# Kernel tuning notes

Measured on AMD Instinct MI355X. Metric: run time of the kernel, lower is better.

Reference implementation:

```python
import jax, jax.numpy as jnp
from jax import lax

D_MODEL = 1024
BATCH = 2
SEQ = 8192
DEPTH = 4
DEC_BATCH = 32
DEC_SEQ = 1
PAST_LEN = 8192
PAGE_SIZE = 128

N_A_LAYERS = DEPTH // 2
N_B_LAYERS = DEPTH - N_A_LAYERS
POOL_WINDOWS = (2, 4, 8, 16)
N_POOL_GROUPS = len(POOL_WINDOWS)
POOL_GROUP = D_MODEL // N_POOL_GROUPS
POOL_BUF = max(POOL_WINDOWS) - 1
HEAD_DIM = 64
N_HEADS = D_MODEL // HEAD_DIM
N_KV_HEADS = 4
GQ = N_HEADS // N_KV_HEADS
ROT_DIM = HEAD_DIM // 4
ROPE_THETA = 500000.0
SEL_BLOCK = 64
N_SEL = 16
WINDOW = 512
CMP_HIDDEN = 128
N_KV_SLOTS = 4
Q_BLOCK = 64
FORCE_SCORE = 1.0e4
D_FF = -(-(8 * D_MODEL) // (3 * 256)) * 256
EPS = 1e-6


def rmsnorm(x, g):
    xf = x.astype(jnp.float32)
    y = xf * lax.rsqrt(jnp.mean(xf * xf, axis=-1, keepdims=True) + EPS)
    return (y * g.astype(jnp.float32)).astype(x.dtype)


def rope_partial(x, pos):
    half = ROT_DIM // 2
    inv = jnp.power(jnp.float32(ROPE_THETA), -jnp.arange(half, dtype=jnp.float32) * 2.0 / ROT_DIM)
    ang = pos.astype(jnp.float32)[:, None] * inv[None, :]
    cos = jnp.cos(ang)[:, None, :].astype(x.dtype)
    sin = jnp.sin(ang)[:, None, :].astype(x.dtype)
    x1 = x[..., :half]
    x2 = x[..., half:ROT_DIM]
    return jnp.concatenate([x1 * cos - x2 * sin, x2 * cos + x1 * sin, x[..., ROT_DIM:]], axis=-1)


def adaln(x, c, w, b, g):
    mod = (c @ w + b)[:, None, :]
    shift, scale, gate = jnp.split(mod, 3, axis=-1)
    return rmsnorm(x, g) * (1 + scale) + shift, gate


def swiglu(h, w_gu, w_down):
    g, u = jnp.split(h @ w_gu, 2, axis=-1)
    return (jax.nn.silu(g) * u) @ w_down


def masked_softmax(s, mask):
    s = jnp.where(mask, s.astype(jnp.float32), -1e30)
    m = jnp.max(s, axis=-1, keepdims=True)
    p = jnp.where(mask, jnp.exp(s - m), 0.0)
    return p / jnp.maximum(jnp.sum(p, axis=-1, keepdims=True), 1e-30)


def pool_mix(h, prefix, pos0, w_grp, scale):
    B, T, D = h.shape
    full = jnp.concatenate([prefix, h], axis=1).astype(jnp.float32)
    cs = jnp.concatenate([jnp.zeros((B, 1, D), jnp.float32), jnp.cumsum(full, axis=1)], axis=1)
    pos = pos0 + jnp.arange(T)
    hi = cs[:, POOL_BUF + 1:POOL_BUF + 1 + T]
    means = []
    for g, w in enumerate(POOL_WINDOWS):
        ch = slice(g * POOL_GROUP, (g + 1) * POOL_GROUP)
        lo = cs[:, POOL_BUF + 1 - w:POOL_BUF + 1 - w + T, ch]
        cnt = jnp.minimum(w, pos + 1).astype(jnp.float32)[None, :, None]
        means.append((hi[:, :, ch] - lo) / cnt)
    pooled = (jnp.concatenate(means, axis=-1) - h.astype(jnp.float32)).reshape(B, T, N_POOL_GROUPS, POOL_GROUP)
    y = jnp.einsum('btgc,gcd->btgd', pooled, w_grp.astype(jnp.float32)).reshape(B, T, D)
    return (y * scale.astype(jnp.float32)).astype(h.dtype)


def compress_blocks(rows, pe, w1, w2):
    B, nb = rows.shape[:2]
    z = (rows + pe[:, None, :]).transpose(0, 1, 3, 2, 4).reshape(B, nb, N_KV_HEADS, SEL_BLOCK * HEAD_DIM)
    return jax.nn.gelu(z @ w1) @ w2


def shared_kv(x, c, pos, kv_prefix, win_prefix, win_keep, p):
    B, T, _ = x.shape
    mod = (c @ p['ada_kv_w'] + p['ada_kv_b'])[:, None, :]
    shift, scale = jnp.split(mod, 2, axis=-1)
    h = rmsnorm(x, p['norm_kv']) * (1 + scale) + shift
    proj = (h @ p['w_kv']).reshape(B, T, 6, N_KV_HEADS, HEAD_DIM)
    k_sel = rope_partial(rmsnorm(proj[:, :, 2], p['k_norm'][1]), pos)
    k_win = rope_partial(rmsnorm(proj[:, :, 4], p['k_norm'][2]), pos)
    rows_new = jnp.stack([proj[:, :, 0], proj[:, :, 1], k_sel, proj[:, :, 3]], axis=2)
    win_full = jnp.concatenate([win_prefix, jnp.stack([k_win, proj[:, :, 5]], axis=2)], axis=1)
    rows = jnp.concatenate([kv_prefix, rows_new], axis=1)
    L = rows.shape[1]
    nb = -(-L // SEL_BLOCK)
    rows = jnp.pad(rows, ((0, 0), (0, nb * SEL_BLOCK - L), (0, 0), (0, 0), (0, 0)))
    blocks = rows.reshape(B, nb, SEL_BLOCK, N_KV_SLOTS, N_KV_HEADS, HEAD_DIM)
    kc = compress_blocks(blocks[:, :, :, 0], p['cmp_pe'][0], p['cmp_w1'][0], p['cmp_w2'][0])
    kc = rope_partial(rmsnorm(kc, p['k_norm'][0]), (jnp.arange(nb) + 1) * SEL_BLOCK - 1)
    vc = compress_blocks(blocks[:, :, :, 1], p['cmp_pe'][1], p['cmp_w1'][1], p['cmp_w2'][1])
    ksb = blocks[:, :, :, 2].transpose(0, 3, 1, 2, 4)
    vsb = blocks[:, :, :, 3].transpose(0, 3, 1, 2, 4)
    return rows_new, win_full[:, -win_keep:], kc, vc, ksb, vsb, win_full[:, :, 0], win_full[:, :, 1]


def nsa_attention(q, gates, kc, vc, ksb, vsb, kw, vw, q_start):
    B, T = q.shape[:2]
    nb = kc.shape[1]
    n_sel = min(N_SEL, nb)
    qb = Q_BLOCK if T % Q_BLOCK == 0 else T
    sm = HEAD_DIM ** -0.5
    blk = jnp.arange(nb)
    blk_end = (blk + 1) * SEL_BLOCK - 1
    b_idx = jnp.arange(B)[:, None, None, None]
    h_idx = jnp.arange(N_KV_HEADS)[None, :, None, None]

    def one_block(i):
        t0 = i * qb
        qq = lax.dynamic_slice_in_dim(q, t0, qb, axis=1).reshape(B, qb, N_KV_HEADS, GQ, HEAD_DIM)
        gg = lax.dynamic_slice_in_dim(gates, t0, qb, axis=1).reshape(B, qb, N_KV_HEADS, GQ, 3)
        pos = q_start + t0 + jnp.arange(qb)
        s_c = jnp.einsum('bqkgd,bnkd->bkgqn', qq, kc) * sm
        p_c = masked_softmax(s_c, blk_end[None, :] <= pos[:, None])
        o_c = jnp.einsum('bkgqn,bnkd->bqkgd', p_c.astype(vc.dtype), vc)
        cur = pos // SEL_BLOCK
        forced = (blk[None, :] == 0) | (blk[None, :] == cur[:, None]) | (blk[None, :] == cur[:, None] - 1)
        imp = jnp.sum(p_c, axis=2)
        imp = jnp.where(forced, FORCE_SCORE, jnp.where(blk[None, :] > cur[:, None], -1.0, imp))
        _, idx = lax.top_k(imp, n_sel)
        k_g = ksb[b_idx, h_idx, idx]
        v_g = vsb[b_idx, h_idx, idx]
        s_s = jnp.einsum('bqkgd,bkqnsd->bkgqns', qq, k_g) * sm
        key_pos = idx[..., None] * SEL_BLOCK + jnp.arange(SEL_BLOCK)
        mask_s = (key_pos <= pos[:, None, None]).reshape(B, N_KV_HEADS, 1, qb, n_sel * SEL_BLOCK)
        p_s = masked_softmax(s_s.reshape(B, N_KV_HEADS, GQ, qb, n_sel * SEL_BLOCK), mask_s)
        o_s = jnp.einsum('bkgqm,bkqmd->bqkgd', p_s.astype(v_g.dtype),
                         v_g.reshape(B, N_KV_HEADS, qb, n_sel * SEL_BLOCK, HEAD_DIM))
        kk = lax.dynamic_slice_in_dim(kw, t0, WINDOW + qb, axis=1)
        vv = lax.dynamic_slice_in_dim(vw, t0, WINDOW + qb, axis=1)
        wpos = q_start - WINDOW + t0 + jnp.arange(WINDOW + qb)
        dist = pos[:, None] - wpos[None, :]
        mask_w = (wpos[None, :] >= 0) & (dist >= 0) & (dist < WINDOW)
        s_w = jnp.einsum('bqkgd,bmkd->bkgqm', qq, kk) * sm
        p_w = masked_softmax(s_w, mask_w)
        o_w = jnp.einsum('bkgqm,bmkd->bqkgd', p_w.astype(vv.dtype), vv)
        o = gg[..., 0:1] * o_c + gg[..., 1:2] * o_s + gg[..., 2:3] * o_w
        return o.astype(q.dtype).reshape(B, qb, N_HEADS * HEAD_DIM)

    out = lax.map(one_block, jnp.arange(T // qb))
    return out.transpose(1, 0, 2, 3).reshape(B, T, N_HEADS * HEAD_DIM)


def forward_group(x, c, q_start, pool_prefix, kv_prefix, win_prefix, win_keep, p):
    B, T, _ = x.shape
    pos = q_start + jnp.arange(T)
    hq = N_HEADS * HEAD_DIM
    new_pool = []
    for l in range(DEPTH):
        if l < N_A_LAYERS:
            h, gate = adaln(x, c, p['ada_w'][l, 0], p['ada_b'][l, 0], p['norm_mix'][l])
            x = x + gate * pool_mix(h, pool_prefix[l], q_start, p['pool_w'][l], p['pool_scale'][l])
            new_pool.append(jnp.concatenate([pool_prefix[l], h], axis=1)[:, -POOL_BUF:])
        else:
            if l == N_A_LAYERS:
                rows_new, win_state, kc, vc, ksb, vsb, kw, vw = shared_kv(x, c, pos, kv_prefix, win_prefix, win_keep, p)
            j = l - N_A_LAYERS
            h, gate = adaln(x, c, p['ada_w'][l, 0], p['ada_b'][l, 0], p['norm_mix'][l])
            qg = h @ p['w_qg'][j]
            q = rope_partial(rmsnorm(qg[..., :hq].reshape(B, T, N_HEADS, HEAD_DIM), p['q_norm'][j]), pos)
            gates = jax.nn.sigmoid(qg[..., hq:]).reshape(B, T, N_HEADS, 3)
            o = nsa_attention(q, gates, kc, vc, ksb, vsb, kw, vw, q_start)
            x = x + gate * (o @ p['w_o'][j])
        h, gate = adaln(x, c, p['ada_w'][l, 1], p['ada_b'][l, 1], p['norm_ffn'][l])
        x = x + gate * swiglu(h, p['w_gate_up'][l], p['w_down'][l])
    return x, rows_new, win_state, jnp.stack(new_pool)


def setup_inputs(seed: int = 0) -> dict:
    key = jax.random.key(seed)
    ks = jax.random.split(key, 32)
    f32 = jnp.float32
    D = D_MODEL
    n_pages = PAST_LEN // PAGE_SIZE
    n_used = DEC_BATCH * n_pages
    n_phys = n_used + max(1, n_used // 4)
    w_buf = min(WINDOW, PAST_LEN)
    hq = N_HEADS * HEAD_DIM

    def nrm(k, shape, s=1.0):
        return jax.random.normal(k, shape, f32) * s

    def gain(k, shape):
        return 1.0 + 0.05 * jax.random.normal(k, shape, f32)

    page_table = jax.random.permutation(ks[5], n_phys)[:n_used].reshape(DEC_BATCH, n_pages).astype(jnp.int32)
    return {
        'x_prompt': nrm(ks[0], (BATCH, SEQ, D)),
        'x_sample': nrm(ks[1], (DEC_BATCH, DEC_SEQ, D)),
        'cache_kv': nrm(ks[2], (n_phys, PAGE_SIZE, N_KV_SLOTS, N_KV_HEADS, HEAD_DIM)),
        'state_kv_win': nrm(ks[3], (DEC_BATCH, w_buf, 2, N_KV_HEADS, HEAD_DIM)),
        'state_pool': nrm(ks[4], (N_A_LAYERS, DEC_BATCH, POOL_BUF, D)),
        'page_table': page_table,
        'c_prompt': nrm(ks[6], (BATCH, D)),
        'c_sample': nrm(ks[7], (DEC_BATCH, D)),
        'ada_w': nrm(ks[8], (DEPTH, 2, D, 3 * D), 0.3 * D ** -0.5),
        'ada_b': nrm(ks[9], (DEPTH, 2, 3 * D), 0.02),
        'norm_mix': gain(ks[10], (DEPTH, D)),
        'norm_ffn': gain(ks[11], (DEPTH, D)),
        'pool_w': nrm(ks[12], (N_A_LAYERS, N_POOL_GROUPS, POOL_GROUP, POOL_GROUP), POOL_GROUP ** -0.5),
        'pool_scale': gain(ks[13], (N_A_LAYERS, D)),
        'ada_kv_w': nrm(ks[14], (D, 2 * D), 0.3 * D ** -0.5),
        'ada_kv_b': nrm(ks[15], (2 * D,), 0.02),
        'norm_kv': gain(ks[16], (D,)),
        'w_kv': nrm(ks[17], (D, 6 * N_KV_HEADS * HEAD_DIM), D ** -0.5),
        'k_norm': gain(ks[18], (3, HEAD_DIM)),
        'cmp_pe': nrm(ks[19], (2, SEL_BLOCK, HEAD_DIM), 0.1),
# ... rest of the reference not shown
```

## Files before the change

### kernel.hip

```cpp
#include <hip/hip_runtime.h>
#include <cstdio>
#include <cstdint>
#include <hip/hip_bf16.h>
#include <cmath>

#ifndef MK_PER_PHASE
#define MK_PER_PHASE 0
#endif

constexpr int D = 1024, SEQ = 8192, NBP = 2, NBS = 32, MP = NBP * SEQ  , MR = MP + NBS  , MPAD = 16640  ;
constexpr int DFF = 2816, NGU = 2 * DFF, NKV = 1536, NQG = 1072, NQGP = 1280, NADA = 8 * 3072 + 2048  ;
constexpr int NBLK = 128, NBATCH = NBP + NBS  , NBLKT = NBATCH * NBLK  ;
constexpr float EPS = 1e-6f;
constexpr float C2 = 0.125f * 1.4426950408889634f;

constexpr size_t O_Y = 0, O_KV = (size_t)MR * 1024, O_WINP = O_KV + (size_t)MR * 1024, O_WINS = O_WINP + (size_t)2 * 512 * 512, O_POOLP = O_WINS + (size_t)32 * 512 * 512,
                 O_POOLS = O_POOLP + (size_t)2 * 2 * 15 * 1024, O_END = O_POOLS + (size_t)2 * 32 * 15 * 1024;
static_assert(O_END == 43577344, "output size");

constexpr size_t MiB = 1u << 20;
constexpr size_t WS_CTL = 0, CTL_ZERO_BYTES = 1 * MiB;
constexpr size_t WS_MODS = 1 * MiB, WS_CB = 8 * MiB, WS_ROPE = 9 * MiB, WS_BIASPE = 10 * MiB;
constexpr size_t WS_ADAT = 16 * MiB, WS_WGU = 68 * MiB, WS_WDN = 112 * MiB, WS_WKV = 134 * MiB, WS_WQG = 137 * MiB, WS_WO = 142 * MiB, WS_POOLW = 146 * MiB, WS_W1T = 147 * MiB;
constexpr size_t WS_XN = 160 * MiB, WS_XN2 = 193 * MiB, WS_H0 = 226 * MiB, WS_H = 291 * MiB, WS_RAWKV = 381 * MiB, WS_RAWQ = 479 * MiB, WS_KVB = 561 * MiB, WS_WINB = 594 * MiB,
// ... 176 lines not shown
struct EpiSwiglu {
    static constexpr bool PERM = true;
    bf16_t* H; int ldh;
    __device__ __forceinline__ void operator()(const f32x4 (&acc)[2][2][4][2], const Unit& u, int wr, int wc, int fr, int fq) const {
        const int row0 = u.pm * BM + wr * 64 + fr, col0 = u.pn * HALF + wc * 32 + 8 * fq;
#pragma unroll
        for (int ai = 0; ai < 2; ++ai)
#pragma unroll
            for (int m = 0; m < 4; ++m) { bf16_t* rowp = H + (size_t)(row0 + ai * HALF + m * 16) * ldh + col0;
                const f32x4 g0 = acc[ai][0][m][0], g1 = acc[ai][0][m][1], u0 = acc[ai][1][m][0], u1 = acc[ai][1][m][1];
                u32x4 w; w.x = cvt_pk_bf16(silu_f(g0[0]) * u0[0], silu_f(g0[1]) * u0[1]); w.y = cvt_pk_bf16(silu_f(g0[2]) * u0[2], silu_f(g0[3]) * u0[3]);
                w.z = cvt_pk_bf16(silu_f(g1[0]) * u1[0], silu_f(g1[1]) * u1[1]); w.w = cvt_pk_bf16(silu_f(g1[2]) * u1[2], silu_f(g1[3]) * u1[3]);
                *(u32x4*)rowp = w; }
    }
};
}

#define XB_TMO      128
#define XB_XCNT(j)  (256  + 64 * (j))
#define XB_XSUB(j)  (1280 + 64 * (j))
#define XB_XGEN(j)  (2304 + 64 * (j))
#define XB_TOP      3328
#define XB_TOPGEN   3392
#define XCD_BAR_WORDS 3456
#define XB_SPIN_CAP (1u << 18)
__device__ __forceinline__ unsigned xb_ld(unsigned* p)              { return __hip_atomic_load(p, __ATOMIC_RELAXED, __HIP_MEMORY_SCOPE_AGENT); }
__device__ __forceinline__ unsigned xb_add(unsigned* p, unsigned v) { return __hip_atomic_fetch_add(p, v, __ATOMIC_RELAXED, __HIP_MEMORY_SCOPE_AGENT); }
__device__ __forceinline__ unsigned xb_xcc_id() { return (unsigned)__builtin_amdgcn_s_getreg((3 << 11) | 20) & 0xFu; }
#define XB_SPIN(cond, bar) do { unsigned _sp = 0; while (cond) { __builtin_amdgcn_s_sleep(1); \
    if ((++_sp & 255u) == 0u) { if (xb_ld(&(bar)[XB_TMO])) break; if (_sp > XB_SPIN_CAP) { atomicAdd(&(bar)[XB_TMO], 1u); break; } } } } while (0)
// ... 50 lines not shown
struct Ctx {
    LAS unsigned char* lds; int tid, lane, wave, vcu, G, gw, NGW;
    float* out; unsigned char* ws;
};

__device__ __forceinline__ Ctx fresh(const Ctx& F) { Ctx C = F; GAS float* go = (GAS float*)F.out; GAS unsigned char* gw_ = (GAS unsigned char*)F.ws;
    asm volatile("" : "+v"(C.tid), "+s"(C.wave), "+s"(C.vcu), "+s"(C.G), "+s"(go), "+s"(gw_)); C.lane = C.tid & 63; C.gw = C.vcu * 8 + C.wave; C.NGW = C.G * 8;
    C.out = (float*)go; C.ws = (unsigned char*)gw_;
    return C; }
__device__ __forceinline__ unsigned char* uni_ptr(const void* p) { const unsigned long long v = (unsigned long long)p; unsigned lo = __builtin_amdgcn_readfirstlane((unsigned)v), hi = __builtin_amdgcn_readfirstlane((unsigned)(v >> 32));
    asm volatile("" : "+s"(lo), "+s"(hi)); return (unsigned char*)(GAS unsigned char*)(((unsigned long long)hi << 32) | lo); }
__device__ __forceinline__ const void* kin(int i) { const char __attribute__((address_space(4)))* kp = (const char __attribute__((address_space(4)))*)__builtin_amdgcn_kernarg_segment_ptr(); asm volatile("" : "+s"(kp));
    const GAS void* p = *(const GAS void* const __attribute__((address_space(4)))*)(kp + 8 * i); return (const void*)p; }
__device__ __forceinline__ void tr_item(const float* W, int N, int K, bf16* WT, int kb, int n0, int drow0, LAS float* scr, int lane) {
    const int k0 = 64 * kb, nn = n0 + (lane & 31); const bool ok = nn < N;
#pragma unroll 8
    for (int i = 0; i < 32; ++i) { const int kk = 2 * i + (lane >> 5); scr[kk * 33 + (lane & 31)] = ok ? W[(size_t)(k0 + kk) * N + nn] : 0.f; }
    LDS_WAIT(); asm volatile("" ::: "memory");
    const int c = lane & 7;
#pragma unroll
    for (int j = 0; j < 4; ++j) { const int n = (lane >> 3) + 8 * j; const LAS float* s = scr + (8 * c) * 33 + n;
        v4u o; o.x = pk2(s[0 * 33], s[1 * 33]); o.y = pk2(s[2 * 33], s[3 * 33]); o.z = pk2(s[4 * 33], s[5 * 33]); o.w = pk2(s[6 * 33], s[7 * 33]);
        *(GAS v4u*)(WT + (size_t)(drow0 + n) * K + k0 + 8 * c) = o; }
    LDS_WAIT(); asm volatile("" ::: "memory");
}
__device__ __forceinline__ void tr_job(const float* W, int N, int K, bf16* WT, int it, int mode, LAS float* scr, int lane) {
    const int nblk = (N + 31) / 32, kb = it / nblk, n0 = 32 * (it % nblk);
    int drow0 = n0;
    if (mode == 1) drow0 = (n0 < DFF) ? 256 * (n0 / 128) + (n0 % 128) : 256 * ((n0 - DFF) / 128) + 128 + ((n0 - DFF) % 128);
    tr_item(W, N, K, WT, kb, n0, drow0, scr, lane);
}
__device__ __forceinline__ void p0_prologue(Ctx& F) {
    LAS float* scr = (LAS float*)(F.lds + F.wave * 16384);
    constexpr int I_ADA = 16 * 96, I_ADAKV = 16 * 64, I_GU = 16 * 176, I_DN = 44 * 32, I_KV = 16 * 48, I_QG = 16 * 34, I_WO = 16 * 32, I_PW = 4 * 8, I_W1 = 64 * 4;
    constexpr int NIT = 8 * I_ADA + I_ADAKV + 4 * I_GU + 4 * I_DN + I_KV + 2 * I_QG + 2 * I_WO + 8 * I_PW + 2 * I_W1;
    for (int it = F.gw; it < NIT; it += F.NGW) {
        int r = it;
        if (r < 8 * I_ADA) { const int s = r / I_ADA; tr_job(((const float*)kin(8)) + (size_t)s * 1024 * 3072, 3072, 1024, ((bf16*)(F.ws + WS_ADAT)) + (size_t)s * 3072 * 1024, r % I_ADA, 0, scr, F.lane); continue; } r -= 8 * I_ADA;
        if (r < I_ADAKV) { tr_job(((const float*)kin(14)), 2048, 1024, ((bf16*)(F.ws + WS_ADAT)) + (size_t)24576 * 1024, r, 0, scr, F.lane); continue; } r -= I_ADAKV;
        if (r < 4 * I_GU) { const int s = r / I_GU; tr_job(((const float*)kin(25)) + (size_t)s * 1024 * NGU, NGU, 1024, ((bf16*)(F.ws + WS_WGU)) + (size_t)s * NGU * 1024, r % I_GU, 1, scr, F.lane); continue; } r -= 4 * I_GU;
        if (r < 4 * I_DN) { const int s = r / I_DN; tr_job(((const float*)kin(26)) + (size_t)s * DFF * 1024, 1024, DFF, ((bf16*)(F.ws + WS_WDN)) + (size_t)s * 1024 * DFF, r % I_DN, 0, scr, F.lane); continue; } r -= 4 * I_DN;
        if (r < I_KV) { tr_job(((const float*)kin(17)), NKV, 1024, ((bf16*)(F.ws + WS_WKV)), r, 0, scr, F.lane); continue; } r -= I_KV;
        if (r < 2 * I_QG) { const int s = r / I_QG; tr_job(((const float*)kin(22)) + (size_t)s * 1024 * NQG, NQG, 1024, ((bf16*)(F.ws + WS_WQG)) + (size_t)s * NQGP * 1024, r % I_QG, 0, scr, F.lane); continue; } r -= 2 * I_QG;
        if (r < 2 * I_WO) { const int s = r / I_WO; tr_job(((const float*)kin(24)) + (size_t)s * 1024 * 1024, 1024, 1024, ((bf16*)(F.ws + WS_WO)) + (size_t)s * 1024 * 1024, r % I_WO, 0, scr, F.lane); continue; } r -= 2 * I_WO;
        if (r < 8 * I_PW) { const int s = r / I_PW; tr_job(((const float*)kin(12)) + (size_t)s * 256 * 256, 256, 256, ((bf16*)(F.ws + WS_POOLW)) + (size_t)s * 256 * 256, r % I_PW, 0, scr, F.lane); continue; } r -= 8 * I_PW;
        { const int s = r / I_W1; tr_job(((const float*)kin(20)) + (size_t)s * 4096 * 128, 128, 4096, ((bf16*)(F.ws + WS_W1T)) + (size_t)s * 128 * 4096, r % I_W1, 0, scr, F.lane); }
    }
    for (int r = F.gw; r < 256; r += F.NGW) {
        const float* src = r < 2 ? ((const float*)kin(6)) + (size_t)r * D : (r < NBATCH ? ((const float*)kin(7)) + (size_t)(r - 2) * D : nullptr);
        unsigned long long* o8 = (unsigned long long*)(((bf16*)(F.ws + WS_CB)) + (size_t)r * D) + F.lane;
#pragma unroll
        for (int j = 0; j < 4; ++j) { f32x4 v = src ? ((const f32x4*)src)[F.lane + 64 * j] : (f32x4){0.f, 0.f, 0.f, 0.f}; o8[64 * j] = (unsigned long long)pk2(v.x, v.y) | ((unsigned long long)pk2(v.z, v.w) << 32); }
    }
    for (int r = F.gw; r < 2 * (NQGP - 1088); r += F.NGW) { const int s = r / (NQGP - 1088), rr = 1088 + r % (NQGP - 1088);
        unsigned long long* o8 = (unsigned long long*)(((bf16*)(F.ws + WS_WQG)) + ((size_t)s * NQGP + rr) * D) + F.lane;
#pragma unroll
        for (int j = 0; j < 4; ++j) o8[64 * j] = 0ull; }
    const int gt = F.gw * 64 + F.lane, NGT = F.NGW * 64;
// ... 22 lines not shown
    return rsqrtf(wave_sum(s) * (1.f / D) + EPS); }
__device__ __forceinline__ void load_mod(const float* mods, int bi, int off, const float* gain, int lane, f32x4 (&A)[4], f32x4 (&S)[4]) {
    const float* mp = mods + (size_t)bi * NADA + off;
#pragma unroll
    for (int j = 0; j < 4; ++j) { const f32x4 g = ((const f32x4*)gain)[lane + 64 * j], sc = ((const f32x4*)(mp + 1024))[lane + 64 * j]; A[j] = g * (sc + 1.f); S[j] = ((const f32x4*)mp)[lane + 64 * j]; }
}
__device__ __forceinline__ void store_row_bf16(bf16* p, int lane, const f32x4 (&v)[4]) {
    unsigned long long* o8 = (unsigned long long*)p + lane;
#pragma unroll
    for (int j = 0; j < 4; ++j) o8[64 * j] = (unsigned long long)pk2(v[j].x, v[j].y) | ((unsigned long long)pk2(v[j].z, v[j].w) << 32);
}
__device__ __forceinline__ void pass_h(Ctx& F, int l, const float* xlo, const float* xhi) {
    const int off = (l * 2 + 0) * 3072; const float* gain = ((const float*)kin(10)) + l * D;
    for (int ch = F.gw; ch < MP / 8; ch += F.NGW) {
        const int b = ch >> 10; f32x4 A[4], S[4]; load_mod(((float*)(F.ws + WS_MODS)), b, off, gain, F.lane, A, S);
        for (int r = 0; r < 8; ++r) { const int row = ch * 8 + r, t = row & (SEQ - 1); f32x4 v[4]; load_row(xrow(xlo, xhi, row), F.lane, v); const float rs = row_rstd(v);
#pragma unroll
            for (int j = 0; j < 4; ++j) { v[j] = v[j] * rs * A[j] + S[j]; ((f32x4*)(((float*)(F.ws + WS_H0)) + (size_t)row * D))[F.lane + 64 * j] = v[j]; }
            if (t >= SEQ - 15) { float* po = F.out + O_POOLP + ((size_t)(l * 2 + b) * 15 + (t - (SEQ - 15))) * D;
#pragma unroll
                for (int j = 0; j < 4; ++j) ((f32x4*)po)[F.lane + 64 * j] = v[j]; } }
    }
    for (int s = F.gw; s < NBS; s += F.NGW) {
        const int row = MP + s; f32x4 A[4], S[4], v[4]; load_mod(((float*)(F.ws + WS_MODS)), 2 + s, off, gain, F.lane, A, S); load_row(xrow(xlo, xhi, row), F.lane, v); const float rs = row_rstd(v);
        const float* sp = ((const float*)kin(4)) + ((size_t)(l * 32 + s) * 15) * D; float* po = F.out + O_POOLS + ((size_t)(l * 32 + s) * 15) * D; f32x4 pl[4];
#pragma unroll
        for (int j = 0; j < 4; ++j) { v[j] = v[j] * rs * A[j] + S[j]; const int w = 2 << j; f32x4 sum = v[j];
            for (int k = 1; k < w; ++k) sum += ((const f32x4*)(sp + (size_t)(15 - k) * D))[F.lane + 64 * j];
            pl[j] = sum * (1.f / (float)w) - v[j]; ((f32x4*)(po + (size_t)14 * D))[F.lane + 64 * j] = v[j]; }
        store_row_bf16(((bf16*)(F.ws + WS_XN2)) + (size_t)row * D, F.lane, pl);
        for (int i = 0; i < 14; ++i)
#pragma unroll
            for (int j = 0; j < 4; ++j) ((f32x4*)(po + (size_t)i * D))[F.lane + 64 * j] = ((const f32x4*)(sp + (size_t)(i + 1) * D))[F.lane + 64 * j];
    }
}
__device__ __forceinline__ void pass_pool(Ctx& F) {
    for (int ch = F.gw; ch < MP / 8; ch += F.NGW) {
        const int row0 = ch * 8, t0 = row0 & (SEQ - 1); f32x4 Sw[4];
#pragma unroll
        for (int j = 0; j < 4; ++j) { const int w = 2 << j; Sw[j] = (f32x4){0.f, 0.f, 0.f, 0.f};
            for (int k = 1; k < w; ++k) if (t0 - k >= 0) Sw[j] += ((const f32x4*)(((float*)(F.ws + WS_H0)) + (size_t)(row0 - k) * D))[F.lane + 64 * j]; }
        for (int r = 0; r < 8; ++r) { const int row = row0 + r, t = t0 + r; f32x4 h[4], pl[4]; load_row(((float*)(F.ws + WS_H0)) + (size_t)row * D, F.lane, h);
#pragma unroll
            for (int j = 0; j < 4; ++j) { const int w = 2 << j; Sw[j] += h[j]; const int cnt = (t + 1) < w ? (t + 1) : w; pl[j] = Sw[j] * (1.f / (float)cnt) - h[j];
                if (t - w + 1 >= 0) Sw[j] -= ((const f32x4*)(((float*)(F.ws + WS_H0)) + (size_t)(row - w + 1) * D))[F.lane + 64 * j]; }
            store_row_bf16(((bf16*)(F.ws + WS_XN2)) + (size_t)row * D, F.lane, pl); }
    }
}
__device__ __forceinline__ void pass_norm(Ctx& F, const float* xlo, const float* xhi, const float* gain1, int off1, bf16* out1, const float* gain2, int off2, bf16* out2) {
    for (int ch = F.gw; ch < (MR + 7) / 8; ch += F.NGW) {
        const int row0 = ch * 8; const bool uni = row0 < MP; f32x4 A1[4], S1[4], A2[4], S2[4];
        if (uni) { load_mod(((float*)(F.ws + WS_MODS)), row0 >> 13, off1, gain1, F.lane, A1, S1); if (out2) load_mod(((float*)(F.ws + WS_MODS)), row0 >> 13, off2, gain2, F.lane, A2, S2); }
        for (int r = 0; r < 8; ++r) { const int row = row0 + r; if (row >= MR) break;
            if (!uni) { load_mod(((float*)(F.ws + WS_MODS)), bidx_of(row), off1, gain1, F.lane, A1, S1); if (out2) load_mod(((float*)(F.ws + WS_MODS)), bidx_of(row), off2, gain2, F.lane, A2, S2); }
            f32x4 v[4], o[4]; load_row(xrow(xlo, xhi, row), F.lane, v); const float rs = row_rstd(v);
#pragma unroll
            for (int j = 0; j < 4; ++j) o[j] = v[j] * rs * A1[j] + S1[j];
            store_row_bf16(out1 + (size_t)row * D, F.lane, o);
            if (out2) {
#pragma unroll
                for (int j = 0; j < 4; ++j) o[j] = v[j] * rs * A2[j] + S2[j];
                store_row_bf16(out2 + (size_t)row * D, F.lane, o); } }
    }
}
__device__ __forceinline__ float rope_lane(float v, int lane, const float* ropep  ) {
    const float other = __shfl_xor(v, 8);
    if (lane < 16) { const f32x2 cs = ((const f32x2*)ropep)[lane & 7]; v = (lane < 8) ? v * cs.x - other * cs.y : v * cs.x + other * cs.y; }
    return v;
}
__device__ __forceinline__ void pass_kvpost(Ctx& F) {
    const int lane = F.lane; const float kn1 = ((const float*)kin(18))[64 + lane], kn2 = ((const float*)kin(18))[128 + lane];
    for (int row = F.gw; row < MR; row += F.NGW) {
        const int pos = row < MP ? (row & (SEQ - 1)) : SEQ; const float* rp = ((float*)(F.ws + WS_ROPE)) + (size_t)pos * 16; const float* raw = ((float*)(F.ws + WS_RAWKV)) + (size_t)row * NKV;
        float* kvo = F.out + O_KV + (size_t)row * 1024; bf16* kvb = ((bf16*)(F.ws + WS_KVB)) + (size_t)row * 1024; bf16* wb = ((bf16*)(F.ws + WS_WINB)) + (size_t)row * 512;
        float* wo = nullptr;
        if (row < MP) { if (pos >= SEQ - 512) wo = F.out + O_WINP + ((size_t)(row >> 13) * 512 + (pos - (SEQ - 512))) * 512; } else wo = F.out + O_WINS + ((size_t)(row - MP) * 512 + 511) * 512;
#pragma unroll 4
        for (int hh = 0; hh < 24; ++hh) { const int slot = hh >> 2, kvh = hh & 3; float v = raw[hh * 64 + lane];
            if (slot == 2 || slot == 4) { const float ss = wave_sum(v * v); v = v * rsqrtf(ss * (1.f / 64.f) + EPS) * (slot == 2 ? kn1 : kn2); v = rope_lane(v, lane, rp); }
            if (slot < 4) { kvo[slot * 256 + kvh * 64 + lane] = v; kvb[slot * 256 + kvh * 64 + lane] = (bf16)f2bf(v); }
            else { wb[(slot - 4) * 256 + kvh * 64 + lane] = (bf16)f2bf(v); if (wo) wo[(slot - 4) * 256 + kvh * 64 + lane] = v; } }
    }
}
__device__ __forceinline__ void pass_qpost(Ctx& F, int j) {
    const int lane = F.lane; const float qn = ((const float*)kin(23))[j * 64 + lane];
    for (int row = F.gw; row < MR; row += F.NGW) {
        const int pos = row < MP ? (row & (SEQ - 1)) : SEQ; const float* rp = ((float*)(F.ws + WS_ROPE)) + (size_t)pos * 16; const float* raw = ((float*)(F.ws + WS_RAWQ)) + (size_t)row * NQGP; bf16* qb = ((bf16*)(F.ws + WS_QB)) + (size_t)row * D;
#pragma unroll 4
        for (int h = 0; h < 16; ++h) { float v = raw[h * 64 + lane]; const float ss = wave_sum(v * v); v = v * rsqrtf(ss * (1.f / 64.f) + EPS) * qn; v = rope_lane(v, lane, rp); qb[h * 64 + lane] = (bf16)f2bf(v * C2); }
        if (lane < 48) { const float g = raw[1024 + lane]; ((float*)(F.ws + WS_GATES))[(size_t)row * 48 + lane] = __builtin_amdgcn_rcpf(1.f + __builtin_amdgcn_exp2f(-1.4426950408889634f * g)); }
    }
}


__device__ __forceinline__ void skinny_res(Ctx& F, const bf16* As, int lda, int a_grp_off, const bf16* Bt, int ldb, int K, const float* in_hi, float* out_hi, const float* mods, int gate_off, const float* cscale) {
    if (F.vcu >= 64) return;
    const int lane = F.lane, w = F.wave, n = lane & 15, kq = lane >> 4, c0 = 16 * F.vcu;
    const bf16* ap = As + (size_t)n * lda + (c0 >> 8) * a_grp_off + 8 * kq; const bf16* bp = Bt + (size_t)(c0 + n) * ldb + 8 * kq;
    const int kper = K >> 3; f32x4 acc0 = {0.f, 0.f, 0.f, 0.f}, acc1 = {0.f, 0.f, 0.f, 0.f};
    for (int k = w * kper; k < (w + 1) * kper; k += 32) {
        const bf16x8 a0 = *(const bf16x8*)(ap + k), a1 = *(const bf16x8*)(ap + (size_t)16 * lda + k), bb = *(const bf16x8*)(bp + k);
        acc0 = __builtin_amdgcn_mfma_f32_16x16x32_bf16(a0, bb, acc0, 0, 0, 0); acc1 = __builtin_amdgcn_mfma_f32_16x16x32_bf16(a1, bb, acc1, 0, 0, 0); }
    LAS f32x4* red = (LAS f32x4*)F.lds;
    red[(w * 2 + 0) * 64 + lane] = acc0; red[(w * 2 + 1) * 64 + lane] = acc1;
    __syncthreads();
    if (w < 2) { f32x4 a = red[w * 64 + lane];
#pragma unroll
        for (int ww = 1; ww < 8; ++ww) a += red[(ww * 2 + w) * 64 + lane];
        const int col = c0 + n; const float cs = cscale ? cscale[col] : 1.f;
// ... 519 lines not shown
                cnt += __shfl_xor(cnt, 8); cnt += __shfl_xor(cnt, 16); cnt += __shfl_xor(cnt, 32);
                if (cnt >= 13) T = c; }
        }
        v4u wd;
#pragma unroll
        for (int kt = 0; kt < 4; ++kt) { unsigned wv = 0u;
#pragma unroll
            for (int r = 0; r < 16; ++r) { const int cr = crow16(r, hi), j = 32 * kt + cr; bool sel;
                if (i >= 16) sel = (j == 0) || (j == i) || (j == i - 1) || (j >= 1 && j <= i - 2 && __float_as_uint(p[kt][r]) >= T); else sel = j <= i;
                wv |= sel ? (1u << cr) : 0u; }
            wv |= (unsigned)__shfl_xor((int)wv, 32); wd[kt] = wv; }
        if (g == 0 && hi == 0) SELM[(size_t)(b * 4 + kvh) * SEQ + t] = wd;
    }
}

constexpr int NPHASES = 33;
__global__ void __launch_bounds__(512, 2) mk_fwd(Args args) {
    extern __shared__ __attribute__((aligned(16))) unsigned char lds_raw[];
    Ctx F;
    F.lds = (LAS unsigned char*)lds_raw; F.tid = threadIdx.x; F.lane = F.tid & 63; F.wave = __builtin_amdgcn_readfirstlane(F.tid >> 6);
    F.G = gridDim.x; { const int bx = blockIdx.x; F.vcu = (F.G % 8 == 0) ? (bx % 8) * (F.G / 8) + bx / 8 : bx; }
    F.gw = F.vcu * 8 + F.wave; F.NGW = F.G * 8;
    F.out = args.out; F.ws = args.ws; unsigned char* ws = args.ws;
    volatile LAS unsigned* MISC = (volatile LAS unsigned*)(F.lds + MISC_OFF);
    for (int u = F.tid; u < (LDS_BYTES - RING_BYTES) / 4; u += 512) ((LAS unsigned*)(F.lds + RING_BYTES))[u] = 0u;
    __syncthreads();
    unsigned* ctl = (unsigned*)(ws + WS_CTL);
    XcdBarrier bar; bar.bar = ctl + CW_BAR; bar.x = 0; bar.st = nullptr;
    const int lo = args.ph_lo, hi = args.ph_hi;
    if (hi - lo > 1) bar = xcd_barrier_post(ctl + CW_BAR, MISC + 8);
    int ph = 0;
// ... 8 lines not shown
    PH_BEGIN p0_prologue(F); PH_CLOSE;
    PH_BEGIN pg8::Gemm g{WSB(WS_CB), WSB(WS_ADAT), D, D, D, 0}; pg8::StaticOrder S; S.init(256, NADA, F.G, bxi); pg8::EpiF32 E{WSF(WS_MODS), NADA, 64, (const float*)kin(9), (const float*)kin(15), 8 * 3072};
        pg8::gemm_phase(F.lds, g, S, E); PH_CLOSE;
    for (int l = 0; l < 4; ++l) {
        if (l < 2) {
            PH_BEGIN pass_h(F, l, XLO, XHI); PH_CLOSE;
            PH_BEGIN pass_pool(F); PH_CLOSE;
            PH_BEGIN pg8::Gemm g{WSB(WS_XN2), WSB(WS_POOLW) + (size_t)l * 1024 * 256, D, 256, 256, 256}; pg8::StaticOrder S; S.init(MP, D, F.G, bxi);
                pg8::EpiRes E{XLO, XHI, X, WSF(WS_MODS), (l * 2 + 0) * 3072 + 2048, (const float*)kin(13) + l * D}; pg8::gemm_phase(F.lds, g, S, E);
                skinny_res(F, WSB(WS_XN2) + (size_t)MP * D, D, 256, WSB(WS_POOLW) + (size_t)l * 1024 * 256, 256, 256, XHI, X + (size_t)MP * D, WSF(WS_MODS), (l * 2 + 0) * 3072 + 2048, (const float*)kin(13) + l * D); PH_CLOSE;
        } else {
            const int j = l - 2;
            PH_BEGIN if (l == 2) pass_norm(F, X, X + (size_t)MP * D, (const float*)kin(10) + l * D, (l * 2 + 0) * 3072, WSB(WS_XN), (const float*)kin(16), 8 * 3072, WSB(WS_XN2));
                     else pass_norm(F, X, X + (size_t)MP * D, (const float*)kin(10) + l * D, (l * 2 + 0) * 3072, WSB(WS_XN), nullptr, 0, nullptr); PH_CLOSE;
            PH_BEGIN
                if (l == 2) { pg8::Gemm g{WSB(WS_XN2), WSB(WS_WKV), D, D, D, 0}; pg8::StaticOrder S; S.init(MPAD, NKV, F.G, bxi); pg8::EpiF32 E{WSF(WS_RAWKV), NKV, MPAD, nullptr, nullptr, 0}; pg8::gemm_phase(F.lds, g, S, E); }
                { pg8::Gemm g{WSB(WS_XN), WSB(WS_WQG) + (size_t)j * NQGP * D, D, D, D, 0}; pg8::StaticOrder S; S.init(MPAD, NQGP, F.G, bxi); pg8::EpiF32 E{WSF(WS_RAWQ), NQGP, MPAD, nullptr, nullptr, 0}; pg8::gemm_phase(F.lds, g, S, E); }
            PH_CLOSE;
            PH_BEGIN if (l == 2) pass_kvpost(F); pass_qpost(F, j); PH_CLOSE;
            if (l == 2) { PH_BEGIN compress_phase(F); PH_CLOSE; }
            PH_BEGIN attn_sample_wg(F); cmpsel_phase(F); PH_CLOSE;
            PH_BEGIN attn_body::attn_phase<8>((char*)lds_raw, F.ws, F.vcu, F.G); PH_CLOSE;
            PH_BEGIN pg8::Gemm g{WSB(WS_OB), WSB(WS_WO) + (size_t)j * D * D, D, D, D, 0}; pg8::StaticOrder S; S.init(MP, D, F.G, bxi);
                pg8::EpiRes E{X, X + (size_t)MP * D, X, WSF(WS_MODS), (l * 2 + 0) * 3072 + 2048, nullptr}; pg8::gemm_phase(F.lds, g, S, E);
                skinny_res(F, WSB(WS_OB) + (size_t)MP * D, D, 0, WSB(WS_WO) + (size_t)j * D * D, D, D, X + (size_t)MP * D, X + (size_t)MP * D, WSF(WS_MODS), (l * 2 + 0) * 3072 + 2048, nullptr); PH_CLOSE;
        }
        PH_BEGIN pass_norm(F, X, X + (size_t)MP * D, (const float*)kin(11) + l * D, (l * 2 + 1) * 3072, WSB(WS_XN), nullptr, 0, nullptr); PH_CLOSE;
        PH_BEGIN pg8::Gemm g{WSB(WS_XN), WSB(WS_WGU) + (size_t)l * NGU * D, D, D, D, 0}; pg8::StaticOrder S; S.init(MPAD, NGU, F.G, bxi); pg8::EpiSwiglu E{WSB(WS_H), DFF}; pg8::gemm_phase(F.lds, g, S, E); PH_CLOSE;
        PH_BEGIN pg8::Gemm g{WSB(WS_H), WSB(WS_WDN) + (size_t)l * D * DFF, DFF, DFF, DFF, 0}; pg8::StaticOrder S; S.init(MP, D, F.G, bxi);
            pg8::EpiRes E{X, X + (size_t)MP * D, X, WSF(WS_MODS), (l * 2 + 1) * 3072 + 2048, nullptr}; pg8::gemm_phase(F.lds, g, S, E);
            skinny_res(F, WSB(WS_H) + (size_t)MP * DFF, DFF, 0, WSB(WS_WDN) + (size_t)l * D * DFF, DFF, DFF, X + (size_t)MP * D, X + (size_t)MP * D, WSF(WS_MODS), (l * 2 + 1) * 3072 + 2048, nullptr); PH_CLOSE;
    }
}

// ... 23 lines not shown
```

Measured before the change: 4.105 ms.

## Fuse KV and QG post-processing into GEMM epilogues, batch row loads in norm passes

The separate KV/Q post-processing phase (per-head RMSNorm, partial rotary, bf16 packing, window copies, sigmoid gates) now runs inside the K/V and query+gate GEMM epilogues. The weight transposes permute columns so each wave's accumulator fragment holds whole heads. This removes a grid-wide phase, its barrier, and the fp32 raw KV/Q round trip through memory. Separately, the norm passes load four rows before reducing them, and the weight-transpose prologue batches its global loads, both to expose more memory-level parallelism. The cost is heavier epilogues with more register pressure and a fragile column-permutation mapping.

```diff
diff --git a/kernel.hip b/kernel.hip
--- a/kernel.hip
+++ b/kernel.hip
@@ -214,6 +214,81 @@
                 *(u32x4*)rowp = w; }
     }
 };
+
+__device__ __forceinline__ void head_post(f32x4 (&v)[2][2], const float* gain, const float* ropep, int fq) {
+    float ss = 0.f;
+#pragma unroll
+    for (int bj = 0; bj < 2; ++bj)
+#pragma unroll
+        for (int n = 0; n < 2; ++n) ss += (v[bj][n].x * v[bj][n].x + v[bj][n].y * v[bj][n].y) + (v[bj][n].z * v[bj][n].z + v[bj][n].w * v[bj][n].w);
+    ss += __shfl_xor(ss, 16); ss += __shfl_xor(ss, 32);
+    const float rs = rsqrtf(ss * (1.f / 64.f) + EPS);
+#pragma unroll
+    for (int bj = 0; bj < 2; ++bj)
+#pragma unroll
+        for (int n = 0; n < 2; ++n) v[bj][n] = v[bj][n] * rs * *(const f32x4*)(gain + 32 * bj + 16 * n + 4 * fq);
+    f32x4 o; o.x = __shfl_xor(v[0][0].x, 32); o.y = __shfl_xor(v[0][0].y, 32); o.z = __shfl_xor(v[0][0].z, 32); o.w = __shfl_xor(v[0][0].w, 32);
+    const f32x4 c0 = *(const f32x4*)(ropep + 8 * (fq & 1)), c1 = *(const f32x4*)(ropep + 8 * (fq & 1) + 4); const f32x4 cv = {c0.x, c0.z, c1.x, c1.z}, sv = {c0.y, c0.w, c1.y, c1.w};
+    v[0][0] = (fq < 2) ? v[0][0] * cv - o * sv : v[0][0] * cv + o * sv;
+}
+__device__ __forceinline__ unsigned long long pk4e(f32x4 v) { return (unsigned long long)cvt_pk_bf16(v.x, v.y) | ((unsigned long long)cvt_pk_bf16(v.z, v.w) << 32); }
+struct EpiKV {
+    static constexpr bool PERM = false;
+    float* kvo; bf16_t* kvb; bf16_t* winb; float* winp; float* wins; const float* knorm; const float* rope;
+    __device__ __forceinline__ void operator()(const f32x4 (&acc)[2][2][4][2], const Unit& u, int wr, int wc, int fr, int fq) const {
+        const int slot = u.pn;
+#pragma unroll
+        for (int ai = 0; ai < 2; ++ai)
+#pragma unroll
+            for (int m = 0; m < 4; ++m) { const int row = u.pm * BM + ai * HALF + wr * 64 + m * 16 + fr;
+                if (row < MR) { const int pos = row < MP ? (row & (SEQ - 1)) : SEQ; f32x4 v[2][2];
+#pragma unroll
+                    for (int bj = 0; bj < 2; ++bj)
+#pragma unroll
+                        for (int n = 0; n < 2; ++n) v[bj][n] = acc[ai][bj][m][n];
+                    if (slot == 2 || slot == 4) head_post(v, knorm + (slot == 2 ? 64 : 128), rope + (size_t)pos * 16, fq);
+                    if (slot < 4) { float* fo = kvo + (size_t)row * 1024 + slot * 256 + wc * 64 + 4 * fq; bf16_t* bo = kvb + (size_t)row * 1024 + slot * 256 + wc * 64 + 4 * fq;
+#pragma unroll
+                        for (int bj = 0; bj < 2; ++bj)
+#pragma unroll
+                            for (int n = 0; n < 2; ++n) { *(f32x4*)(fo + 32 * bj + 16 * n) = v[bj][n]; *(unsigned long long*)(bo + 32 * bj + 16 * n) = pk4e(v[bj][n]); } }
+                    else { bf16_t* bo = winb + (size_t)row * 512 + (slot - 4) * 256 + wc * 64 + 4 * fq; float* fo = nullptr;
+                        if (row < MP) { if (pos >= SEQ - 512) fo = winp + ((size_t)(row >> 13) * 512 + (pos - (SEQ - 512))) * 512; } else fo = wins + ((size_t)(row - MP) * 512 + 511) * 512;
+                        if (fo) fo += (slot - 4) * 256 + wc * 64 + 4 * fq;
+#pragma unroll
+                        for (int bj = 0; bj < 2; ++bj)
+#pragma unroll
+                            for (int n = 0; n < 2; ++n) { *(unsigned long long*)(bo + 32 * bj + 16 * n) = pk4e(v[bj][n]); if (fo) *(f32x4*)(fo + 32 * bj + 16 * n) = v[bj][n]; } } } }
+    }
+};
+struct EpiQG {
+    static constexpr bool PERM = false;
+    bf16_t* qb; float* gates; const float* qnorm; const float* rope;
+    __device__ __forceinline__ void operator()(const f32x4 (&acc)[2][2][4][2], const Unit& u, int wr, int wc, int fr, int fq) const {
+#pragma unroll
+        for (int ai = 0; ai < 2; ++ai)
+#pragma unroll
+            for (int m = 0; m < 4; ++m) { const int row = u.pm * BM + ai * HALF + wr * 64 + m * 16 + fr;
+                if (row < MR) {
+                    if (u.pn < 4) { const int pos = row < MP ? (row & (SEQ - 1)) : SEQ; f32x4 v[2][2];
+#pragma unroll
+                        for (int bj = 0; bj < 2; ++bj)
+#pragma unroll
+                            for (int n = 0; n < 2; ++n) v[bj][n] = acc[ai][bj][m][n];
+                        head_post(v, qnorm, rope + (size_t)pos * 16, fq);
+                        bf16_t* bo = qb + (size_t)row * D + (4 * u.pn + wc) * 64 + 4 * fq;
+#pragma unroll
+                        for (int bj = 0; bj < 2; ++bj)
+#pragma unroll
+                            for (int n = 0; n < 2; ++n) *(unsigned long long*)(bo + 32 * bj + 16 * n) = pk4e(v[bj][n] * C2); }
+                    else if (wc < 2) {
+#pragma unroll
+                        for (int n = 0; n < 2; ++n) if (wc == 0 || n == 0) { const f32x4 a = acc[ai][0][m][n]; f32x4 g;
+                            g.x = __builtin_amdgcn_rcpf(1.f + __builtin_amdgcn_exp2f(-1.4426950408889634f * a.x)); g.y = __builtin_amdgcn_rcpf(1.f + __builtin_amdgcn_exp2f(-1.4426950408889634f * a.y));
+                            g.z = __builtin_amdgcn_rcpf(1.f + __builtin_amdgcn_exp2f(-1.4426950408889634f * a.z)); g.w = __builtin_amdgcn_rcpf(1.f + __builtin_amdgcn_exp2f(-1.4426950408889634f * a.w));
+                            *(f32x4*)(gates + (size_t)row * 48 + 32 * wc + 16 * n + 4 * fq) = g; } } } }
+    }
+};
 }
 
 #define XB_TMO      128
@@ -294,8 +369,11 @@
     const GAS void* p = *(const GAS void* const __attribute__((address_space(4)))*)(kp + 8 * i); return (const void*)p; }
 __device__ __forceinline__ void tr_item(const float* W, int N, int K, bf16* WT, int kb, int n0, int drow0, LAS float* scr, int lane) {
     const int k0 = 64 * kb, nn = n0 + (lane & 31); const bool ok = nn < N;
-#pragma unroll 8
-    for (int i = 0; i < 32; ++i) { const int kk = 2 * i + (lane >> 5); scr[kk * 33 + (lane & 31)] = ok ? W[(size_t)(k0 + kk) * N + nn] : 0.f; }
+    float tv[32];
+#pragma unroll
+    for (int i = 0; i < 32; ++i) tv[i] = ok ? W[(size_t)(k0 + 2 * i + (lane >> 5)) * N + nn] : 0.f;
+#pragma unroll
+    for (int i = 0; i < 32; ++i) scr[(2 * i + (lane >> 5)) * 33 + (lane & 31)] = tv[i];
     LDS_WAIT(); asm volatile("" ::: "memory");
     const int c = lane & 7;
 #pragma unroll
@@ -308,6 +386,8 @@
     const int nblk = (N + 31) / 32, kb = it / nblk, n0 = 32 * (it % nblk);
     int drow0 = n0;
     if (mode == 1) drow0 = (n0 < DFF) ? 256 * (n0 / 128) + (n0 % 128) : 256 * ((n0 - DFF) / 128) + 128 + ((n0 - DFF) % 128);
+    if (mode == 2 && n0 < 6144) drow0 = 256 * (n0 / 256) + 128 * ((n0 % 64) / 32) + 32 * ((n0 % 256) / 64);
+    if (mode == 3 && n0 < 1024) drow0 = 256 * (n0 / 256) + 128 * ((n0 % 64) / 32) + 32 * ((n0 % 256) / 64);
     tr_item(W, N, K, WT, kb, n0, drow0, scr, lane);
 }
 __device__ __forceinline__ void p0_prologue(Ctx& F) {
@@ -320,8 +400,8 @@
         if (r < I_ADAKV) { tr_job(((const float*)kin(14)), 2048, 1024, ((bf16*)(F.ws + WS_ADAT)) + (size_t)24576 * 1024, r, 0, scr, F.lane); continue; } r -= I_ADAKV;
         if (r < 4 * I_GU) { const int s = r / I_GU; tr_job(((const float*)kin(25)) + (size_t)s * 1024 * NGU, NGU, 1024, ((bf16*)(F.ws + WS_WGU)) + (size_t)s * NGU * 1024, r % I_GU, 1, scr, F.lane); continue; } r -= 4 * I_GU;
         if (r < 4 * I_DN) { const int s = r / I_DN; tr_job(((const float*)kin(26)) + (size_t)s * DFF * 1024, 1024, DFF, ((bf16*)(F.ws + WS_WDN)) + (size_t)s * 1024 * DFF, r % I_DN, 0, scr, F.lane); continue; } r -= 4 * I_DN;
-        if (r < I_KV) { tr_job(((const float*)kin(17)), NKV, 1024, ((bf16*)(F.ws + WS_WKV)), r, 0, scr, F.lane); continue; } r -= I_KV;
-        if (r < 2 * I_QG) { const int s = r / I_QG; tr_job(((const float*)kin(22)) + (size_t)s * 1024 * NQG, NQG, 1024, ((bf16*)(F.ws + WS_WQG)) + (size_t)s * NQGP * 1024, r % I_QG, 0, scr, F.lane); continue; } r -= 2 * I_QG;
+        if (r < I_KV) { tr_job(((const float*)kin(17)), NKV, 1024, ((bf16*)(F.ws + WS_WKV)), r, 2, scr, F.lane); continue; } r -= I_KV;
+        if (r < 2 * I_QG) { const int s = r / I_QG; tr_job(((const float*)kin(22)) + (size_t)s * 1024 * NQG, NQG, 1024, ((bf16*)(F.ws + WS_WQG)) + (size_t)s * NQGP * 1024, r % I_QG, 3, scr, F.lane); continue; } r -= 2 * I_QG;
         if (r < 2 * I_WO) { const int s = r / I_WO; tr_job(((const float*)kin(24)) + (size_t)s * 1024 * 1024, 1024, 1024, ((bf16*)(F.ws + WS_WO)) + (size_t)s * 1024 * 1024, r % I_WO, 0, scr, F.lane); continue; } r -= 2 * I_WO;
         if (r < 8 * I_PW) { const int s = r / I_PW; tr_job(((const float*)kin(12)) + (size_t)s * 256 * 256, 256, 256, ((bf16*)(F.ws + WS_POOLW)) + (size_t)s * 256 * 256, r % I_PW, 0, scr, F.lane); continue; } r -= 8 * I_PW;
         { const int s = r / I_W1; tr_job(((const float*)kin(20)) + (size_t)s * 4096 * 128, 128, 4096, ((bf16*)(F.ws + WS_W1T)) + (size_t)s * 128 * 4096, r % I_W1, 0, scr, F.lane); }
@@ -374,12 +454,17 @@
     const int off = (l * 2 + 0) * 3072; const float* gain = ((const float*)kin(10)) + l * D;
     for (int ch = F.gw; ch < MP / 8; ch += F.NGW) {
         const int b = ch >> 10; f32x4 A[4], S[4]; load_mod(((float*)(F.ws + WS_MODS)), b, off, gain, F.lane, A, S);
-        for (int r = 0; r < 8; ++r) { const int row = ch * 8 + r, t = row & (SEQ - 1); f32x4 v[4]; load_row(xrow(xlo, xhi, row), F.lane, v); const float rs = row_rstd(v);
-#pragma unroll
-            for (int j = 0; j < 4; ++j) { v[j] = v[j] * rs * A[j] + S[j]; ((f32x4*)(((float*)(F.ws + WS_H0)) + (size_t)row * D))[F.lane + 64 * j] = v[j]; }
-            if (t >= SEQ - 15) { float* po = F.out + O_POOLP + ((size_t)(l * 2 + b) * 15 + (t - (SEQ - 15))) * D;
-#pragma unroll
-                for (int j = 0; j < 4; ++j) ((f32x4*)po)[F.lane + 64 * j] = v[j]; } }
+        for (int rb = 0; rb < 8; rb += 4) {
+            f32x4 v[4][4];
+#pragma unroll
+            for (int r = 0; r < 4; ++r) load_row(xrow(xlo, xhi, ch * 8 + rb + r), F.lane, v[r]);
+#pragma unroll
+            for (int r = 0; r < 4; ++r) { const int row = ch * 8 + rb + r, t = row & (SEQ - 1); const float rs = row_rstd(v[r]);
+#pragma unroll
+                for (int j = 0; j < 4; ++j) { v[r][j] = v[r][j] * rs * A[j] + S[j]; ((f32x4*)(((float*)(F.ws + WS_H0)) + (size_t)row * D))[F.lane + 64 * j] = v[r][j]; }
+                if (t >= SEQ - 15) { float* po = F.out + O_POOLP + ((size_t)(l * 2 + b) * 15 + (t - (SEQ - 15))) * D;
+#pragma unroll
+                    for (int j = 0; j < 4; ++j) ((f32x4*)po)[F.lane + 64 * j] = v[r][j]; } } }
     }
     for (int s = F.gw; s < NBS; s += F.NGW) {
         const int row = MP + s; f32x4 A[4], S[4], v[4]; load_mod(((float*)(F.ws + WS_MODS)), 2 + s, off, gain, F.lane, A, S); load_row(xrow(xlo, xhi, row), F.lane, v); const float rs = row_rstd(v);
@@ -408,51 +493,38 @@
     }
 }
 __device__ __forceinline__ void pass_norm(Ctx& F, const float* xlo, const float* xhi, const float* gain1, int off1, bf16* out1, const float* gain2, int off2, bf16* out2) {
+    const float* mods = (const float*)(F.ws + WS_MODS);
     for (int ch = F.gw; ch < (MR + 7) / 8; ch += F.NGW) {
         const int row0 = ch * 8; const bool uni = row0 < MP; f32x4 A1[4], S1[4], A2[4], S2[4];
-        if (uni) { load_mod(((float*)(F.ws + WS_MODS)), row0 >> 13, off1, gain1, F.lane, A1, S1); if (out2) load_mod(((float*)(F.ws + WS_MODS)), row0 >> 13, off2, gain2, F.lane, A2, S2); }
-        for (int r = 0; r < 8; ++r) { const int row = row0 + r; if (row >= MR) break;
-            if (!uni) { load_mod(((float*)(F.ws + WS_MODS)), bidx_of(row), off1, gain1, F.lane, A1, S1); if (out2) load_mod(((float*)(F.ws + WS_MODS)), bidx_of(row), off2, gain2, F.lane, A2, S2); }
-            f32x4 v[4], o[4]; load_row(xrow(xlo, xhi, row), F.lane, v); const float rs = row_rstd(v);
-#pragma unroll
-            for (int j = 0; j < 4; ++j) o[j] = v[j] * rs * A1[j] + S1[j];
-            store_row_bf16(out1 + (size_t)row * D, F.lane, o);
-            if (out2) {
-#pragma unroll
-                for (int j = 0; j < 4; ++j) o[j] = v[j] * rs * A2[j] + S2[j];
-                store_row_bf16(out2 + (size_t)row * D, F.lane, o); } }
-    }
-}
-__device__ __forceinline__ float rope_lane(float v, int lane, const float* ropep  ) {
-    const float other = __shfl_xor(v, 8);
-    if (lane < 16) { const f32x2 cs = ((const f32x2*)ropep)[lane & 7]; v = (lane < 8) ? v * cs.x - other * cs.y : v * cs.x + other * cs.y; }
+        if (uni) { load_mod(mods, row0 >> 13, off1, gain1, F.lane, A1, S1); if (out2) load_mod(mods, row0 >> 13, off2, gain2, F.lane, A2, S2); }
+        for (int rb = 0; rb < 8; rb += 4) {
+            f32x4 v[4][4];
+#pragma unroll
+            for (int r = 0; r < 4; ++r) { const int row = (row0 + rb + r) < MR ? (row0 + rb + r) : MR - 1; load_row(xrow(xlo, xhi, row), F.lane, v[r]); }
+#pragma unroll
+            for (int r = 0; r < 4; ++r) { const int row = row0 + rb + r; if (row < MR) {
+                if (!uni) { load_mod(mods, bidx_of(row), off1, gain1, F.lane, A1, S1); if (out2) load_mod(mods, bidx_of(row), off2, gain2, F.lane, A2, S2); }
+                f32x4 o[4]; const float rs = row_rstd(v[r]);
+#pragma unroll
+                for (int j = 0; j < 4; ++j) o[j] = v[r][j] * rs * A1[j] + S1[j];
+                store_row_bf16(out1 + (size_t)row * D, F.lane, o);
+                if (out2) {
+#pragma unroll
+                    for (int j = 0; j < 4; ++j) o[j] = v[r][j] * rs * A2[j] + S2[j];
+                    store_row_bf16(out2 + (size_t)row * D, F.lane, o); } } }
+        }
+    }
+}
+__device__ __forceinline__ f32x4 head_norm_rope(f32x4 v, const float* gain  , const float* ropep  , int lane) {
+    const int q = lane & 15; float ss = (v.x * v.x + v.y * v.y) + (v.z * v.z + v.w * v.w);
+    ss += __shfl_xor(ss, 1); ss += __shfl_xor(ss, 2); ss += __shfl_xor(ss, 4); ss += __shfl_xor(ss, 8);
+    v = v * rsqrtf(ss * (1.f / 64.f) + EPS) * *(const f32x4*)(gain + 4 * q);
+    f32x4 o; o.x = __shfl_xor(v.x, 2); o.y = __shfl_xor(v.y, 2); o.z = __shfl_xor(v.z, 2); o.w = __shfl_xor(v.w, 2);
+    if (q < 4) { const f32x4 c0 = *(const f32x4*)(ropep + 8 * (q & 1)), c1 = *(const f32x4*)(ropep + 8 * (q & 1) + 4); const f32x4 cv = {c0.x, c0.z, c1.x, c1.z}, sv = {c0.y, c0.w, c1.y, c1.w};
+        v = (q < 2) ? v * cv - o * sv : v * cv + o * sv; }
     return v;
 }
-__device__ __forceinline__ void pass_kvpost(Ctx& F) {
-    const int lane = F.lane; const float kn1 = ((const float*)kin(18))[64 + lane], kn2 = ((const float*)kin(18))[128 + lane];
-    for (int row = F.gw; row < MR; row += F.NGW) {
-        const int pos = row < MP ? (row & (SEQ - 1)) : SEQ; const float* rp = ((float*)(F.ws + WS_ROPE)) + (size_t)pos * 16; const float* raw = ((float*)(F.ws + WS_RAWKV)) + (size_t)row * NKV;
-        float* kvo = F.out + O_KV + (size_t)row * 1024; bf16* kvb = ((bf16*)(F.ws + WS_KVB)) + (size_t)row * 1024; bf16* wb = ((bf16*)(F.ws + WS_WINB)) + (size_t)row * 512;
-        float* wo = nullptr;
-        if (row < MP) { if (pos >= SEQ - 512) wo = F.out + O_WINP + ((size_t)(row >> 13) * 512 + (pos - (SEQ - 512))) * 512; } else wo = F.out + O_WINS + ((size_t)(row - MP) * 512 + 511) * 512;
-#pragma unroll 4
-        for (int hh = 0; hh < 24; ++hh) { const int slot = hh >> 2, kvh = hh & 3; float v = raw[hh * 64 + lane];
-            if (slot == 2 || slot == 4) { const float ss = wave_sum(v * v); v = v * rsqrtf(ss * (1.f / 64.f) + EPS) * (slot == 2 ? kn1 : kn2); v = rope_lane(v, lane, rp); }
-            if (slot < 4) { kvo[slot * 256 + kvh * 64 + lane] = v; kvb[slot * 256 + kvh * 64 + lane] = (bf16)f2bf(v); }
-            else { wb[(slot - 4) * 256 + kvh * 64 + lane] = (bf16)f2bf(v); if (wo) wo[(slot - 4) * 256 + kvh * 64 + lane] = v; } }
-    }
-}
-__device__ __forceinline__ void pass_qpost(Ctx& F, int j) {
-    const int lane = F.lane; const float qn = ((const float*)kin(23))[j * 64 + lane];
-    for (int row = F.gw; row < MR; row += F.NGW) {
-        const int pos = row < MP ? (row & (SEQ - 1)) : SEQ; const float* rp = ((float*)(F.ws + WS_ROPE)) + (size_t)pos * 16; const float* raw = ((float*)(F.ws + WS_RAWQ)) + (size_t)row * NQGP; bf16* qb = ((bf16*)(F.ws + WS_QB)) + (size_t)row * D;
-#pragma unroll 4
-        for (int h = 0; h < 16; ++h) { float v = raw[h * 64 + lane]; const float ss = wave_sum(v * v); v = v * rsqrtf(ss * (1.f / 64.f) + EPS) * qn; v = rope_lane(v, lane, rp); qb[h * 64 + lane] = (bf16)f2bf(v * C2); }
-        if (lane < 48) { const float g = raw[1024 + lane]; ((float*)(F.ws + WS_GATES))[(size_t)row * 48 + lane] = __builtin_amdgcn_rcpf(1.f + __builtin_amdgcn_exp2f(-1.4426950408889634f * g)); }
-    }
-}
-
-
+__device__ __forceinline__ unsigned long long pk4(f32x4 v) { return (unsigned long long)pk2(v.x, v.y) | ((unsigned long long)pk2(v.z, v.w) << 32); }
 __device__ __forceinline__ void skinny_res(Ctx& F, const bf16* As, int lda, int a_grp_off, const bf16* Bt, int ldb, int K, const float* in_hi, float* out_hi, const float* mods, int gate_off, const float* cscale) {
     if (F.vcu >= 64) return;
     const int lane = F.lane, w = F.wave, n = lane & 15, kq = lane >> 4, c0 = 16 * F.vcu;
@@ -1002,7 +1074,7 @@
     }
 }
 
-constexpr int NPHASES = 33;
+constexpr int NPHASES = 31;
 __global__ void __launch_bounds__(512, 2) mk_fwd(Args args) {
     extern __shared__ __attribute__((aligned(16))) unsigned char lds_raw[];
     Ctx F;
@@ -1041,10 +1113,11 @@
             PH_BEGIN if (l == 2) pass_norm(F, X, X + (size_t)MP * D, (const float*)kin(10) + l * D, (l * 2 + 0) * 3072, WSB(WS_XN), (const float*)kin(16), 8 * 3072, WSB(WS_XN2));
                      else pass_norm(F, X, X + (size_t)MP * D, (const float*)kin(10) + l * D, (l * 2 + 0) * 3072, WSB(WS_XN), nullptr, 0, nullptr); PH_CLOSE;
             PH_BEGIN
-                if (l == 2) { pg8::Gemm g{WSB(WS_XN2), WSB(WS_WKV), D, D, D, 0}; pg8::StaticOrder S; S.init(MPAD, NKV, F.G, bxi); pg8::EpiF32 E{WSF(WS_RAWKV), NKV, MPAD, nullptr, nullptr, 0}; pg8::gemm_phase(F.lds, g, S, E); }
-                { pg8::Gemm g{WSB(WS_XN), WSB(WS_WQG) + (size_t)j * NQGP * D, D, D, D, 0}; pg8::StaticOrder S; S.init(MPAD, NQGP, F.G, bxi); pg8::EpiF32 E{WSF(WS_RAWQ), NQGP, MPAD, nullptr, nullptr, 0}; pg8::gemm_phase(F.lds, g, S, E); }
+                if (l == 2) { pg8::Gemm g{WSB(WS_XN2), WSB(WS_WKV), D, D, D, 0}; pg8::StaticOrder S; S.init(MPAD, NKV, F.G, bxi);
+                    pg8::EpiKV E{F.out + O_KV, WSB(WS_KVB), WSB(WS_WINB), F.out + O_WINP, F.out + O_WINS, (const float*)kin(18), WSF(WS_ROPE)}; pg8::gemm_phase(F.lds, g, S, E); }
+                { pg8::Gemm g{WSB(WS_XN), WSB(WS_WQG) + (size_t)j * NQGP * D, D, D, D, 0}; pg8::StaticOrder S; S.init(MPAD, NQGP, F.G, bxi);
+                    pg8::EpiQG E{WSB(WS_QB), WSF(WS_GATES), (const float*)kin(23) + j * 64, WSF(WS_ROPE)}; pg8::gemm_phase(F.lds, g, S, E); }
             PH_CLOSE;
-            PH_BEGIN if (l == 2) pass_kvpost(F); pass_qpost(F, j); PH_CLOSE;
             if (l == 2) { PH_BEGIN compress_phase(F); PH_CLOSE; }
             PH_BEGIN attn_sample_wg(F); cmpsel_phase(F); PH_CLOSE;
             PH_BEGIN attn_body::attn_phase<8>((char*)lds_raw, F.ws, F.vcu, F.G); PH_CLOSE;
```

Result: faster. 3.686 ms (-10.2%).
